# Kernel optimization log

Measured on AMD Instinct MI355X. Metric: run time of the kernel, lower is better.

## Reference

```python
"""Hybrid decoder trunk: macaron SwiGLU FFNs around a Hymba-style parallel-head-group token mixer.

Each layer (pre-RMSNorm, plain residual adds):
  x = x + 1/2 * SwiGLU_1(RMSNorm(x))
  x = x + W_out [ PoolMixer(A) | ForgettingAttention(B) | ConformerConv(C) ](RMSNorm(x) @ W_in)
  x = x + 1/2 * SwiGLU_2(RMSNorm(x))
followed by one final RMSNorm.

Inputs : x (BATCH, SEQ, D_MODEL) float32 plus per-layer parameters stacked on a leading DEPTH axis.
Output : (BATCH, SEQ, D_MODEL) float32.
All token mixers are causal (position t reads positions <= t).
"""
import math
import jax, jax.numpy as jnp
from jax import lax

D_MODEL = 1024
BATCH = 4
SEQ = 8192
DEPTH = 2

D_MIX = D_MODEL
D_FF = 2816
NORM_EPS = 1e-6

POOL_WINDOWS = (2, 4, 8, 16)
POOL_GROUPS = len(POOL_WINDOWS)
POOL_GROUP_DIM = 64
POOL_WIDTH = POOL_GROUPS * POOL_GROUP_DIM

ATTN_HEADS = 8
HEAD_DIM = 64
ATTN_WIDTH = ATTN_HEADS * HEAD_DIM
Q_BLOCK = 128

CONV_WIDTH_CH = D_MIX - POOL_WIDTH - ATTN_WIDTH
CONV_KERNEL = 31

IN_COLS = POOL_WIDTH + 3 * ATTN_WIDTH + ATTN_HEADS + 2 * CONV_WIDTH_CH


def rms_norm(x, g):
    x32 = x.astype(jnp.float32)
    y = x32 * lax.rsqrt(jnp.mean(x32 * x32, axis=-1, keepdims=True) + NORM_EPS)
    return (y * g.astype(jnp.float32)).astype(x.dtype)


def layer_norm(x, g, b):
    x32 = x.astype(jnp.float32)
    mu = jnp.mean(x32, axis=-1, keepdims=True)
    xc = x32 - mu
    var = jnp.mean(xc * xc, axis=-1, keepdims=True)
    y = xc * lax.rsqrt(var + NORM_EPS)
    return (y * g.astype(jnp.float32) + b.astype(jnp.float32)).astype(x.dtype)


def swiglu(h, w_gate, w_up, w_down):
    return (jax.nn.silu(h @ w_gate) * (h @ w_up)) @ w_down


def causal_window_mean(u, w):
    """Trailing mean over the last w positions (fewer at the start), cumulative-sum form. u: (B,S,C)."""
    S = u.shape[1]
    u32 = u.astype(jnp.float32)
    cs = jnp.cumsum(u32, axis=1)
    lagged = jnp.pad(cs, ((0, 0), (w, 0), (0, 0)))[:, :S]
    count = jnp.minimum(jnp.arange(S) + 1, w).astype(jnp.float32)
    return ((cs - lagged) / count[None, :, None]).astype(u.dtype)


def pool_mixer(u, pool_w, pool_scale):
    """u: (B,S,POOL_WIDTH) -> (B,S,POOL_WIDTH). Group g: mean over trailing window w_g minus token, per-group linear, per-channel scale."""
    B, S, _ = u.shape
    ug = u.reshape(B, S, POOL_GROUPS, POOL_GROUP_DIM)
    pooled = jnp.stack(
        [causal_window_mean(ug[:, :, g], w) - ug[:, :, g] for g, w in enumerate(POOL_WINDOWS)],
        axis=2)
    mixed = jnp.einsum('bsgc,gcd->bsgd', pooled, pool_w)
    return mixed.reshape(B, S, POOL_WIDTH) * pool_scale


def forgetting_attention(q, k, v, z_f, forget_bias):
    """q,k,v: (B,S,H,Dh); z_f: (B,S,H) forget-gate logits. logit[t,s] = q.k/sqrt(d) + F[t] - F[s], F = cumsum log f."""
    B, S, H, Dh = q.shape
    n_blk = S // Q_BLOCK
    scale = 1.0 / math.sqrt(Dh)
    log_f = jax.nn.log_sigmoid(z_f.astype(jnp.float32) + forget_bias.astype(jnp.float32))
    F = jnp.cumsum(log_f, axis=1).transpose(0, 2, 1)
    qh = q.transpose(0, 2, 1, 3)
    kh = k.transpose(0, 2, 1, 3)
    vh = v.transpose(0, 2, 1, 3)
    q_blocks = qh.reshape(B, H, n_blk, Q_BLOCK, Dh).transpose(2, 0, 1, 3, 4)
    F_blocks = F.reshape(B, H, n_blk, Q_BLOCK).transpose(2, 0, 1, 3)
    k_pos = jnp.arange(S)

    def one_block(args):
        q_i, F_i, i = args
        s = jnp.einsum('bhqd,bhkd->bhqk', q_i, kh).astype(jnp.float32) * scale
        s = s + F_i[..., None] - F[:, :, None, :]
        q_pos = i * Q_BLOCK + jnp.arange(Q_BLOCK)
        mask = k_pos[None, :] <= q_pos[:, None]
        s = jnp.where(mask[None, None], s, -jnp.inf)
        p = jax.nn.softmax(s, axis=-1)
        return jnp.einsum('bhqk,bhkd->bhqd', p.astype(vh.dtype), vh)

    out = lax.map(one_block, (q_blocks, F_blocks, jnp.arange(n_blk)))
    return out.transpose(1, 0, 3, 2, 4).reshape(B, S, H * Dh)


def conformer_conv(h_glu, conv_w, conv_b, ln_g, ln_b):
    """h_glu: (B,S,2C) pointwise-projected input. GLU -> causal depthwise conv (31) -> LayerNorm -> swish.
    The closing pointwise projection is the C-rows of the shared output projection."""
    a, g = jnp.split(h_glu, 2, axis=-1)
    u = a * jax.nn.sigmoid(g)
    y = lax.conv_general_dilated(
        u, conv_w[:, None, :].astype(u.dtype), window_strides=(1,),
        padding=[(CONV_KERNEL - 1, 0)], dimension_numbers=('NWC', 'WIO', 'NWC'),
        feature_group_count=CONV_WIDTH_CH) + conv_b
    return jax.nn.silu(layer_norm(y, ln_g, ln_b))


def token_mixer(h, w_in, pool_w, pool_scale, forget_bias, conv_w, conv_b, conv_ln_g, conv_ln_b, w_out):
    B, S, _ = h.shape
    p = h @ w_in
    o = 0
    u_pool = p[..., o:o + POOL_WIDTH]; o += POOL_WIDTH
    q = p[..., o:o + ATTN_WIDTH]; o += ATTN_WIDTH
    k = p[..., o:o + ATTN_WIDTH]; o += ATTN_WIDTH
    v = p[..., o:o + ATTN_WIDTH]; o += ATTN_WIDTH
    z_f = p[..., o:o + ATTN_HEADS]; o += ATTN_HEADS
    h_glu = p[..., o:o + 2 * CONV_WIDTH_CH]
    shp = (B, S, ATTN_HEADS, HEAD_DIM)
    y_a = pool_mixer(u_pool, pool_w, pool_scale)
    y_b = forgetting_attention(q.reshape(shp), k.reshape(shp), v.reshape(shp), z_f, forget_bias)
    y_c = conformer_conv(h_glu, conv_w, conv_b, conv_ln_g, conv_ln_b)
    return jnp.concatenate([y_a, y_b, y_c], axis=-1) @ w_out


def setup_inputs(seed: int = 0) -> dict:
    key = jax.random.key(seed)
    ks = jax.random.split(key, 24)

    def nrm(k, shape, scale):
        return jax.random.normal(k, shape, jnp.float32) * scale

    def gain(k, shape):
        return 1.0 + 0.02 * jax.random.normal(k, shape, jnp.float32)

    L = DEPTH
    return {
        "x": nrm(ks[0], (BATCH, SEQ, D_MODEL), 1.0),
        "ffn1_norm": gain(ks[1], (L, D_MODEL)),
        "ffn1_w_gate": nrm(ks[2], (L, D_MODEL, D_FF), D_MODEL ** -0.5),
        "ffn1_w_up": nrm(ks[3], (L, D_MODEL, D_FF), D_MODEL ** -0.5),
        "ffn1_w_down": nrm(ks[4], (L, D_FF, D_MODEL), D_FF ** -0.5),
        "mix_norm": gain(ks[5], (L, D_MODEL)),
        "w_in": nrm(ks[6], (L, D_MODEL, IN_COLS), D_MODEL ** -0.5),
        "pool_w": nrm(ks[7], (L, POOL_GROUPS, POOL_GROUP_DIM, POOL_GROUP_DIM), POOL_GROUP_DIM ** -0.5),
        "pool_scale": gain(ks[8], (L, POOL_WIDTH)),
        "forget_bias": 2.0 + 0.1 * jax.random.normal(ks[9], (L, ATTN_HEADS), jnp.float32),
        "conv_w": nrm(ks[10], (L, CONV_KERNEL, CONV_WIDTH_CH), CONV_KERNEL ** -0.5),
        "conv_b": nrm(ks[11], (L, CONV_WIDTH_CH), 0.02),
        "conv_ln_g": gain(ks[12], (L, CONV_WIDTH_CH)),
        "conv_ln_b": nrm(ks[13], (L, CONV_WIDTH_CH), 0.02),
        "w_out": nrm(ks[14], (L, D_MIX, D_MODEL), D_MIX ** -0.5),
        "ffn2_norm": gain(ks[15], (L, D_MODEL)),
        "ffn2_w_gate": nrm(ks[16], (L, D_MODEL, D_FF), D_MODEL ** -0.5),
        "ffn2_w_up": nrm(ks[17], (L, D_MODEL, D_FF), D_MODEL ** -0.5),
        "ffn2_w_down": nrm(ks[18], (L, D_FF, D_MODEL), D_FF ** -0.5),
        "final_norm": gain(ks[19], (D_MODEL,)),
    }


def reference(x, ffn1_norm, ffn1_w_gate, ffn1_w_up, ffn1_w_down, mix_norm, w_in, pool_w, pool_scale,
              forget_bias, conv_w, conv_b, conv_ln_g, conv_ln_b, w_out, ffn2_norm, ffn2_w_gate,
              ffn2_w_up, ffn2_w_down, final_norm):
    for l in range(DEPTH):
        x = x + 0.5 * swiglu(rms_norm(x, ffn1_norm[l]), ffn1_w_gate[l], ffn1_w_up[l], ffn1_w_down[l])
        x = x + token_mixer(rms_norm(x, mix_norm[l]), w_in[l], pool_w[l], pool_scale[l], forget_bias[l],
                            conv_w[l], conv_b[l], conv_ln_g[l], conv_ln_b[l], w_out[l])
        x = x + 0.5 * swiglu(rms_norm(x, ffn2_norm[l]), ffn2_w_gate[l], ffn2_w_up[l], ffn2_w_down[l])
    return rms_norm(x, final_norm)
```

## Files before the change

kernel.hip:

```cpp
#include <hip/hip_runtime.h>
#include <hip/hip_cooperative_groups.h>
#include <hip/hip_bf16.h>
#include <cstdio>
#include <cstdint>
#include <cmath>
namespace cg = cooperative_groups;
namespace pg8 {
#define PG8_LAS __attribute__((address_space(3)))
typedef unsigned short bf16_t;
typedef short bf16x8 __attribute__((ext_vector_type(8)));
typedef float f32x4 __attribute__((ext_vector_type(4)));
typedef unsigned u32x4 __attribute__((ext_vector_type(4)));
constexpr int BM = 256, BK = 64, HALF = 128, HTB = HALF * BK * 2  , STAGE_BYTES = 8 * HTB, NXCD = 8, WGM = 8;

__host__ __device__ __forceinline__ int lds_byte(int r, int c) { const int st = (r >> 4) * 2 + (c >> 5), rr = r & 15, cc = c & 31, ob = rr * 64 + cc * 2; return st * 1024 + (ob ^ (((ob >> 9) & 1) << 5)); }
__host__ __device__ __forceinline__ void stage_rc(int b, int& R, int& C) { const int st = b / 1024, sb = b % 1024, swz = sb ^ (((sb >> 9) & 1) << 5); R = (st >> 1) * 16 + swz / 64; C = (st & 1) * 32 + (swz % 64) / 2; }
__host__ __device__ __forceinline__ int perm32(int rho) { const int n = rho >> 4, i = rho & 15; return 8 * (i >> 2) + 4 * n + (i & 3); }

struct Unit { int pm, pn; };
struct Gemm { const bf16_t* A; const bf16_t* Bt; int M, N, K; };

struct StaticOrder {
    int nM, nN, nwg, G, c;
    __host__ __device__ void init(int M, int N, int G_, int c_) { nM = M / BM; nN = N / BM; nwg = nM * nN; G = G_; c = c_; }
// ... 407 lines not shown
  WAIT_BAR(3);
  qkt(pA0,pA1,Kbase,qr,r32,hi);asm volatile("s_nop 15\n\ts_nop 7":"+v"(pA0),"+v"(pA1));CMASK(pA0,pA1,0);
  START(pA0,pA1);
  _Pragma("unroll") for(int r=0;r<16;++r)pA1[r]=__builtin_amdgcn_exp2f(pA1[r]);
  FINIT(pB0,pB1,1);
  WAIT_BAR(0);
  DMA_K(3,0);DMA_V(1,SLOTB);
  ROT();
  kload8(kf,kp0+sl_cur);
  WAIT_BAR(2);
  s16x4 vlo[8],vhi[8]; u32x4 pw0,pw1,pw2,pw3;
  #define PKW(P,B) cvtpk_s(P[B],P[B+1])
  #define PAF(k) __builtin_bit_cast(bf16x8,pw##k)
  #define VFR(i) (bf16x8){vlo[i][0],vlo[i][1],vlo[i][2],vlo[i][3],vhi[i][0],vhi[i][1],vhi[i][2],vhi[i][3]}
  #define PIN(x) asm volatile("":"+v"(x))
  #define MX3(a,b,c) __builtin_fmaxf(__builtin_fmaxf((a),(b)),(c))
  #define GAPA(MF,A0,A1,A2,A3,W0,W1,PW) do{ MF; sacc+=A0; sacc+=A1; sacc+=A2; sacc+=A3; PIN(sacc); W0; W1; PIN(PW); SBAR(); }while(0)
  #define EX(v) __builtin_amdgcn_exp2f(v)
  #define GAPB(MF,X,B) do{ MF; X[B]=EX(X[B]); X[B+1]=EX(X[B+1]); X[B+2]=EX(X[B+2]); X[B+3]=EX(X[B+3]); PIN(X); SBAR(); }while(0)
  #define VRD(i) do{ vlo[i]=vtr(vp_+(((i)>>2)*4096+((i)&3)*1024)); vhi[i]=vtr(vp_+(((i)>>2)*4096+((i)&3)*1024+512)); }while(0)
  #define KRD(G,j) do{ if(G){ kload2(kf,kp0+sl_next,j); SBAR(); } }while(0)
  #define STEP(C0,C1,P0,P1,t,GK,GV,GL) do{ SBAR(); \
    const lds_cptr vp_=vp0+sl_prev; \
    VRD(0); SBAR(); float sacc=(P0[0]+P0[1]); \
    GAPA(C0=__builtin_amdgcn_mfma_f32_32x32x16_bf16(kf[0],qr[0],C0,0,0,0),   P0[2],P0[3],P0[4],P0[5],     pw0[0]=PKW(P0,0), pw0[1]=PKW(P0,2), pw0); \
    VRD(4); SBAR(); GAPA(C1=__builtin_amdgcn_mfma_f32_32x32x16_bf16(kf[1],qr[0],C1,0,0,0),   P0[6],P0[7],P0[8],P0[9],     pw0[2]=PKW(P0,4), pw0[3]=PKW(P0,6), pw0); \
    VRD(1); SBAR(); GAPA(C0=__builtin_amdgcn_mfma_f32_32x32x16_bf16(kf[2],qr[1],C0,0,0,0),   P0[10],P0[11],P0[12],P0[13], pw1[0]=PKW(P0,8), pw1[1]=PKW(P0,10), pw1); \
    VRD(5); SBAR(); GAPA(C1=__builtin_amdgcn_mfma_f32_32x32x16_bf16(kf[3],qr[1],C1,0,0,0),   P0[14],P0[15],P1[0],P1[1],   pw1[2]=PKW(P0,12),pw1[3]=PKW(P0,14), pw1); \
    VRD(2); SBAR(); GAPA(C0=__builtin_amdgcn_mfma_f32_32x32x16_bf16(kf[4],qr[2],C0,0,0,0),   P1[2],P1[3],P1[4],P1[5],     pw2[0]=PKW(P1,0), pw2[1]=PKW(P1,2), pw2); \
    VRD(6); SBAR(); GAPA(C1=__builtin_amdgcn_mfma_f32_32x32x16_bf16(kf[5],qr[2],C1,0,0,0),   P1[6],P1[7],P1[8],P1[9],     pw2[2]=PKW(P1,4), pw2[3]=PKW(P1,6), pw2); \
    VRD(3); SBAR(); GAPA(C0=__builtin_amdgcn_mfma_f32_32x32x16_bf16(kf[6],qr[3],C0,0,0,0),   P1[10],P1[11],P1[12],P1[13], pw3[0]=PKW(P1,8), pw3[1]=PKW(P1,10), pw3); \
    VRD(7); SBAR(); GAPA(C1=__builtin_amdgcn_mfma_f32_32x32x16_bf16(kf[7],qr[3],C1,0,0,0),   P1[14],P1[15],0.f,0.f,       pw3[2]=PKW(P1,12),pw3[3]=PKW(P1,14), pw3); \
    l_reg+=sacc; \
    if(GK){DMA_K((t)+3,sl_cur);} if(GV){DMA_V((t)+1,sl_next);} \
    CMASK(C0,C1,t); \
    { float a=MX3(C0[0],C0[1],C1[0]),b=MX3(C0[2],C0[3],C1[1]); a=MX3(a,C1[2],C1[3]); \
      _Pragma("unroll") for(int r=4;r<16;r+=4){a=MX3(a,C0[r],C0[r+1]);b=MX3(b,C0[r+2],C0[r+3]);a=MX3(a,C1[r],C1[r+1]);b=MX3(b,C1[r+2],C1[r+3]);} \
      float rm=__builtin_fmaxf(a,b); { auto rr=__builtin_amdgcn_permlane32_swap(__float_as_uint(rm),__float_as_uint(rm),false,false); rm=__builtin_fmaxf(__uint_as_float(rr[0]),__uint_as_float(rr[1])); } \
      resc=false; \
      if(__builtin_expect(__any(rm>(float)THRL),0)){ const float dl=__builtin_fmaxf(rm,0.f); mhat+=dl; \
        _Pragma("unroll") for(int r=0;r<16;++r){C0[r]-=dl;C1[r]-=dl;} \
        const float f=__builtin_amdgcn_exp2f(-dl); l_reg*=f; if(hi==0)wsf[r32]=f; resc=true; } } \
    SBAR(); \
    GAPB(o[0]=__builtin_amdgcn_mfma_f32_32x32x16_bf16(PAF(0),VFR(0),o[0],0,0,0), C0,0); \
    GAPB(o[1]=__builtin_amdgcn_mfma_f32_32x32x16_bf16(PAF(0),VFR(4),o[1],0,0,0), C0,4); \
    KRD(GL,0); GAPB(o[0]=__builtin_amdgcn_mfma_f32_32x32x16_bf16(PAF(1),VFR(1),o[0],0,0,0), C0,8); \
    KRD(GL,1); GAPB(o[1]=__builtin_amdgcn_mfma_f32_32x32x16_bf16(PAF(1),VFR(5),o[1],0,0,0), C0,12); \
    KRD(GL,2); GAPB(o[0]=__builtin_amdgcn_mfma_f32_32x32x16_bf16(PAF(2),VFR(2),o[0],0,0,0), C1,0); \
    KRD(GL,3); GAPB(o[1]=__builtin_amdgcn_mfma_f32_32x32x16_bf16(PAF(2),VFR(6),o[1],0,0,0), C1,4); \
    GAPB(o[0]=__builtin_amdgcn_mfma_f32_32x32x16_bf16(PAF(3),VFR(3),o[0],0,0,0), C1,8); \
    GAPB(o[1]=__builtin_amdgcn_mfma_f32_32x32x16_bf16(PAF(3),VFR(7),o[1],0,0,0), C1,12); \
    if(GL){ FINIT(P0,P1,(t)+1); } \
    }while(0)
  #define ENDW(tt) do{ if((tt)+3<NT){WAIT_BAR(2);} else if((tt)+2<NT){WAIT_BAR(1);} else {WAIT_BAR(0);} }while(0)
  int t=1;
  for(;t<=3&&t+1<NT;t+=2){
    STEP(pB0,pB1,pA0,pA1,t,(t+3<NT),(t+1<NT),(t+1<NT));       ENDW(t);   RESC(); ROT();
    STEP(pA0,pA1,pB0,pB1,t+1,(t+4<NT),(t+2<NT),(t+2<NT));     ENDW(t+1); RESC(); ROT();
  }
  #undef CMASK
  #define CMASK(P0,P1,t) do{}while(0)
  for(;t+5<NT;t+=2){
    STEP(pB0,pB1,pA0,pA1,t,true,true,true);     WAIT_BAR(2); RESC(); ROT();
    STEP(pA0,pA1,pB0,pB1,t+1,true,true,true);   WAIT_BAR(2); RESC(); ROT();
  }
  for(;t+1<NT;t+=2){
    STEP(pB0,pB1,pA0,pA1,t,(t+3<NT),(t+1<NT),(t+1<NT));       ENDW(t);   RESC(); ROT();
    STEP(pA0,pA1,pB0,pB1,t+1,(t+4<NT),(t+2<NT),(t+2<NT));     ENDW(t+1); RESC(); ROT();
  }
  #undef CMASK
  #define CMASK(P0,P1,t) do{int jb_=3-(t); if(jb_>=0)cmask(P0,P1,jb_,qrel,hi);}while(0)
  STEP(pB0,pB1,pA0,pA1,NT-1,false,false,false); RESC();
  { float sacc=pB0[0]+pB0[1]; _Pragma("unroll") for(int r=2;r<16;++r)sacc+=pB0[r]; _Pragma("unroll") for(int r=0;r<16;++r)sacc+=pB1[r]; l_reg+=sacc;
    pw0=(u32x4){PKW(pB0,0),PKW(pB0,2),PKW(pB0,4),PKW(pB0,6)};pw1=(u32x4){PKW(pB0,8),PKW(pB0,10),PKW(pB0,12),PKW(pB0,14)};pw2=(u32x4){PKW(pB1,0),PKW(pB1,2),PKW(pB1,4),PKW(pB1,6)};pw3=(u32x4){PKW(pB1,8),PKW(pB1,10),PKW(pB1,12),PKW(pB1,14)};
    SBAR(); pv(o,vb0+sl_cur,PAF(0),PAF(1),PAF(2),PAF(3)); }
  #undef PKW
  #undef PAF
  #undef VFR
  #undef PIN
  #undef MX3
  #undef GAPA
  #undef GAPB
  #undef EX
  #undef VRD
  #undef KRD
  #undef STEP
  #undef ENDW
  #undef FINIT
  {auto rr=__builtin_amdgcn_permlane32_swap(__float_as_uint(l_reg),__float_as_uint(l_reg),false,false);l_reg=__uint_as_float(rr[0])+__uint_as_float(rr[1]);}
  if(hi==0)wsf[32+r32]=l_reg;asm volatile("s_waitcnt lgkmcnt(0)":::"memory");
  float rli[16];
  #pragma unroll
  for(int r=0;r<16;++r)rli[r]=__builtin_amdgcn_rcpf(wsf[32+crow(r,hi)]);
  bf16*Ow=O+(rowbase+q0+wid*QBLK)*PO+OCOL+h*D;
  { bf16*stg=(bf16*)(shm+LDS_OST)+wid*2048;
    #pragma unroll
    for(int r=0;r<16;++r){const int orow=crow(r,hi);
      #pragma unroll
      for(int d0=0;d0<2;++d0)stg[orow*64+d0*32+r32]=__float2bfloat16(o[d0][r]*rli[r]);}
    asm volatile("s_waitcnt lgkmcnt(0)":::"memory");
    #pragma unroll
    for(int i=0;i<4;++i){const int row=i*8+(lane>>3),ch=lane&7; const u32x4 v=*(const u32x4*)(stg+row*64+ch*8); ATTN_STORE16(Ow+(long)row*PO+ch*8,v);} }
  asm volatile("s_waitcnt lgkmcnt(0)\n\ts_barrier":::"memory");
  #undef DMA_K
  #undef DMA_V
  #undef CMASK
  #undef START
  #undef RESC
  #undef ROT
}
constexpr int ATTN_LDS_BYTES=LDS_BYTES;
#undef SBAR
#undef WAIT_BAR
}
constexpr int NWAVES = 8;
#ifndef MK_PER_PHASE
#define MK_PER_PHASE 0
#endif
#ifndef MK_USE_CG
#define MK_USE_CG 0
#endif
constexpr int BATCH = 4, SEQ = 8192, D = 1024, FF = 2816, DEPTH = 2, NH = 8;
constexpr int M = BATCH * SEQ;
constexpr int NGU = 2 * FF;
constexpr int NWIN = 2560;
constexpr int IN_COLS = 2312;
constexpr size_t MiB = 1u << 20;
constexpr size_t WS_CTL = 0, CTL_ZERO_BYTES = 64 * 1024;
constexpr size_t WS_SS = 1 * MiB;
constexpr size_t WS_LF = 3 * MiB;
constexpr size_t WS_W = 4 * MiB, W_LAYER = 40 * MiB;
constexpr size_t W_GU1 = 0, W_D1 = 11 * MiB, W_WIN = 16 * MiB + 512 * 1024, W_WOUT = 21 * MiB + 512 * 1024, W_GU2 = 23 * MiB + 512 * 1024, W_D2 = 34 * MiB + 512 * 1024;
constexpr size_t WS_XB = 84 * MiB;
constexpr size_t WS_R = 148 * MiB;
constexpr size_t WS_UP = WS_R, WS_Q = WS_R + 16 * MiB, WS_K = WS_R + 48 * MiB, WS_V = WS_R + 80 * MiB, WS_CU = WS_R + 112 * MiB, WS_Y = WS_R + 128 * MiB;
constexpr size_t WS_END = WS_R + 192 * MiB;
static_assert((size_t)M * FF * 2 <= 192 * MiB && (size_t)NGU * D * 2 == 11 * MiB && (size_t)D * FF * 2 == 5 * MiB + 512 * 1024 && (size_t)NWIN * D * 2 == 5 * MiB, "d_ws map");
constexpr int CW_KMAX = 256;
constexpr int CW_BAR = 1024;
constexpr int RING_OFF = 0, RING_BYTES = 131072;
constexpr int LDSCTL_OFF = RING_BYTES, MISC_OFF = LDSCTL_OFF + 320;
constexpr int LDS_BYTES = 147456;
static_assert(attn_body::ATTN_LDS_BYTES <= RING_BYTES && pg8::STAGE_BYTES <= RING_BYTES, "LDS map");

#define GAS __attribute__((address_space(1)))
#define LAS __attribute__((address_space(3)))
typedef unsigned short bf16;
typedef unsigned v4u __attribute__((ext_vector_type(4)));
typedef unsigned v2u __attribute__((ext_vector_type(2)));
typedef float f32x4 __attribute__((ext_vector_type(4)));
#define RLX_AGENT __ATOMIC_RELAXED, __HIP_MEMORY_SCOPE_AGENT
#define LDS_WAIT() asm volatile("s_waitcnt lgkmcnt(0)" ::: "memory")
__device__ __forceinline__ unsigned f2bf(float f) { unsigned u = __builtin_bit_cast(unsigned, f); return (u + 0x7fffu + ((u >> 16) & 1u)) >> 16; }
__device__ __forceinline__ unsigned pk2(float lo, float hi) { return f2bf(lo) | (f2bf(hi) << 16); }
__device__ __forceinline__ float bflo(unsigned w) { return __builtin_bit_cast(float, w << 16); }
__device__ __forceinline__ float bfhi(unsigned w) { return __builtin_bit_cast(float, w & 0xffff0000u); }
__device__ __forceinline__ float wave_sum(float v) {
#pragma unroll
    for (int o = 1; o < 64; o <<= 1) v += __shfl_xor(v, o);
    return v;
}
#define XB_TMO      128
#define XB_XCNT(j)  (256  + 64 * (j))
#define XB_XSUB(j)  (1280 + 64 * (j))
#define XB_XGEN(j)  (2304 + 64 * (j))
#define XB_TOP      3328
#define XB_TOPGEN   3392
#define XCD_BAR_WORDS 3456
#define XB_SPIN_CAP (1u << 18)

__device__ __forceinline__ unsigned xb_ld(unsigned* p)              { return __hip_atomic_load(p, __ATOMIC_RELAXED, __HIP_MEMORY_SCOPE_AGENT); }
__device__ __forceinline__ unsigned xb_add(unsigned* p, unsigned v) { return __hip_atomic_fetch_add(p, v, __ATOMIC_RELAXED, __HIP_MEMORY_SCOPE_AGENT); }
__device__ __forceinline__ unsigned xb_xcc_id() { return (unsigned)__builtin_amdgcn_s_getreg((3 << 11) | 20) & 0xFu; }
#define XB_SPIN(cond, bar) do { unsigned _sp = 0; while (cond) { __builtin_amdgcn_s_sleep(1); \
    if ((++_sp & 255u) == 0u) { if (xb_ld(&(bar)[XB_TMO])) break; if (_sp > XB_SPIN_CAP) { atomicAdd(&(bar)[XB_TMO], 1u); break; } } } } while (0)

struct XcdBarrier {
    unsigned* bar; unsigned x;
    volatile LAS unsigned* st;
};

__device__ __forceinline__ XcdBarrier xcd_barrier_post(unsigned* bar, volatile LAS unsigned* st) {
    XcdBarrier b; b.bar = bar; b.x = xb_xcc_id(); b.st = st;
    if (threadIdx.x == 0) (void)xb_add(&bar[XB_XCNT(b.x)], 1u);
    return b;
}
__device__ __forceinline__ void xcd_barrier_complete(unsigned* bar, unsigned x, unsigned& nloc, unsigned& nx) {
    const unsigned G = gridDim.x * gridDim.y * gridDim.z;
    unsigned sum, cnt, mine, sp = 0u;
    for (;;) {
        sum = 0u; cnt = 0u; mine = 0u;
#pragma unroll
        for (unsigned j = 0; j < 16; ++j) { const unsigned c = xb_ld(&bar[XB_XCNT(j)]); sum += c; cnt += (c > 0u) ? 1u : 0u; mine = (j == x) ? c : mine; }
        if (sum == G) break;
        __builtin_amdgcn_s_sleep(1);
        if ((++sp & 255u) == 0u) { if (xb_ld(&bar[XB_TMO])) break; if (sp > XB_SPIN_CAP) { atomicAdd(&bar[XB_TMO], 1u); break; } }
    }
    nloc = mine > 0u ? mine : 1u; nx = cnt > 0u ? cnt : 1u;
}

__device__ __forceinline__ void xcd_barrier(const XcdBarrier& b) {
    asm volatile("s_waitcnt vmcnt(0)" ::: "memory");
    __syncthreads();
    if (threadIdx.x == 0) {
        unsigned* bar = b.bar;
        __builtin_amdgcn_s_waitcnt(0);
        unsigned nloc = b.st[0], nx = b.st[1];
        if (nloc == 0u) { xcd_barrier_complete(bar, b.x, nloc, nx); b.st[0] = nloc; b.st[1] = nx; }
        const unsigned old = xb_add(&bar[XB_XSUB(b.x)], 1u);
        const unsigned gen = old / nloc;
        if (old + 1u == (gen + 1u) * nloc) {
            __builtin_amdgcn_fence(__ATOMIC_RELEASE, "agent");
            asm volatile("s_waitcnt vmcnt(0)" ::: "memory");
            const unsigned og = xb_add(&bar[XB_TOP], 1u);
            const unsigned tg = og / nx;
            if (og + 1u == (tg + 1u) * nx) xb_add(&bar[XB_TOPGEN], 1u);
            else XB_SPIN(xb_ld(&bar[XB_TOPGEN]) == tg, bar);
            __builtin_amdgcn_fence(__ATOMIC_ACQUIRE, "agent");
            xb_add(&bar[XB_XGEN(b.x)], 1u);
            asm volatile("s_waitcnt vmcnt(0)" ::: "memory");
        } else {
            XB_SPIN(xb_ld(&bar[XB_XGEN(b.x)]) == gen, bar);
            __builtin_amdgcn_fence(__ATOMIC_ACQUIRE, "agent");
            asm volatile("s_waitcnt vmcnt(0)" ::: "memory");
        }
    }
    __syncthreads();
}
__device__ __forceinline__ void tr_item(const float* W, int N, int col0, int ncols, int k0, const float* gain, bf16* WT, int K, int drow0, LAS float* scr, int lane) {
    const int c = lane & 31; float tv[32];
    const float* wp = W + (size_t)(k0 + (lane >> 5)) * N + col0 + (c < ncols ? c : 0); const float gsel = (c < ncols) ? 1.f : 0.f;
#pragma unroll
    for (int i = 0; i < 32; ++i) tv[i] = wp[(size_t)(2 * i) * N];
    if (gain) {
#pragma unroll
        for (int i = 0; i < 32; ++i) tv[i] *= gain[k0 + 2 * i + (lane >> 5)]; }
#pragma unroll
    for (int i = 0; i < 32; ++i) scr[(2 * i + (lane >> 5)) * 33 + c] = tv[i] * gsel;
    LDS_WAIT(); asm volatile("" ::: "memory");
    const int c8 = lane & 7;
#pragma unroll
    for (int j = 0; j < 4; ++j) { const int n = (lane >> 3) + 8 * j; const LAS float* s = scr + (8 * c8) * 33 + n;
        v4u o; o.x = pk2(s[0 * 33], s[1 * 33]); o.y = pk2(s[2 * 33], s[3 * 33]); o.z = pk2(s[4 * 33], s[5 * 33]); o.w = pk2(s[6 * 33], s[7 * 33]);
        *(GAS v4u*)(WT + (size_t)(drow0 + n) * K + k0 + 8 * c8) = o; }
    LDS_WAIT(); asm volatile("" ::: "memory");
}
struct Args { const float* in[20]; float* out; unsigned char* ws; int ph_lo, ph_hi; };
#define PIn Args
__device__ __forceinline__ void p0_prologue(const PIn& P, unsigned char* ws, LAS unsigned char* lds, int vcu, int G, int wave, int lane) {
    { int t_ = threadIdx.x; asm volatile("" : "+v"(t_)); lane = t_ & 63; wave = __builtin_amdgcn_readfirstlane(t_ >> 6); }
    LAS float* scr = (LAS float*)(lds + RING_OFF + wave * 16384);
    const int gw = vcu * NWAVES + wave, NGW = G * NWAVES;
    constexpr int I_G = (D / 64) * (FF / 32), I_DN = (FF / 64) * (D / 32), I_IN = (D / 64) * 73, I_OUT = 12 * (D / 32);
    constexpr int PER_LAYER = 6 * I_G + I_IN + I_OUT;
    static_assert(I_G == I_DN, "item counts");
    for (int it = gw; it < DEPTH * PER_LAYER; it += NGW) {
        const int l = it / PER_LAYER; int r = it - l * PER_LAYER;
        unsigned char* wl = ws + WS_W + (size_t)l * W_LAYER;
        if (r < 3 * I_G || r >= 3 * I_G + I_IN + I_OUT) {
            const bool second = r >= 3 * I_G; if (second) r -= 3 * I_G + I_IN + I_OUT;
            const int which = r / I_G; r -= which * I_G;
            const float* nrm = (second ? P.in[15] : P.in[1]) + (size_t)l * D;
            if (which < 2) { const float* W = (second ? (which ? P.in[17] : P.in[16]) : (which ? P.in[3] : P.in[2])) + (size_t)l * D * FF; const int kb = r / (FF / 32), nb = r % (FF / 32), n0 = 32 * nb;
                tr_item(W, FF, n0, 32, 64 * kb, nrm, (bf16*)(wl + (second ? W_GU2 : W_GU1)), D, 256 * (n0 >> 7) + (n0 & 127) + 128 * which, scr, lane); }
            else { const float* W = (second ? P.in[18] : P.in[4]) + (size_t)l * FF * D; const int kb = r / (D / 32), nb = r % (D / 32);
                tr_item(W, D, 32 * nb, 32, 64 * kb, nullptr, (bf16*)(wl + (second ? W_D2 : W_D1)), FF, 32 * nb, scr, lane); }
            continue;
        }
        r -= 3 * I_G;
        if (r < I_IN) {
            const float* W = P.in[6] + (size_t)l * D * IN_COLS; const float* nrm = P.in[5] + (size_t)l * D; const int kb = r / 73, nb = r % 73;
            int col0, ncols = 32, drow0;
            if (nb < 56) { col0 = 32 * nb; drow0 = 32 * nb; }
            else if (nb < 64) { const int j = 32 * (nb - 56); col0 = 1800 + j; drow0 = 1792 + 256 * (j >> 7) + (j & 127); }
            else if (nb < 72) { const int j = 32 * (nb - 64); col0 = 2056 + j; drow0 = 1792 + 256 * (j >> 7) + 128 + (j & 127); }
            else { col0 = 1792; ncols = 8; drow0 = 2304; }
            tr_item(W, IN_COLS, col0, ncols, 64 * kb, nrm, (bf16*)(wl + W_WIN), D, drow0, scr, lane);
            continue;
        }
        r -= I_IN;
        { const float* W = P.in[14] + (size_t)l * D * D; const int kb = r / (D / 32), nb = r % (D / 32);
          tr_item(W, D, 32 * nb, 32, 256 + 64 * kb, nullptr, (bf16*)(wl + W_WOUT), D, 32 * nb, scr, lane); }
    }
    { const int gt = gw * 64 + lane, NT_ = NGW * 64;
      for (int e = gt; e < DEPTH * D * 256; e += NT_) { const int l = e / (D * 256), r = e - l * (D * 256), n = r >> 8, k = r & 255, g = k >> 6, c = k & 63;
          const float* pw = P.in[7] + ((size_t)((l * 4 + g) * 64 + c)) * 64; const float* ps = P.in[8] + (size_t)l * 256 + 64 * g; const float* wo = P.in[14] + (size_t)l * D * D + (size_t)(64 * g) * D + n;
          float s = 0.f;
#pragma unroll 8
          for (int d = 0; d < 64; ++d) s += pw[d] * ps[d] * wo[(size_t)d * D];
          ((bf16*)(ws + WS_W + (size_t)l * W_LAYER + W_WOUT))[(size_t)n * D + k] = (bf16)f2bf(s); } }
    { const float* x = P.in[0]; bf16* XB = (bf16*)(ws + WS_XB); float* SS = (float*)(ws + WS_SS);
      for (int m0 = gw * 4; m0 < M; m0 += NGW * 4) { f32x4 v[4][4];
#pragma unroll
          for (int q = 0; q < 4; ++q) { const GAS f32x4* xr = (const GAS f32x4*)(x + (size_t)(m0 + q) * D) + lane;
#pragma unroll
              for (int j = 0; j < 4; ++j) v[q][j] = xr[64 * j]; }
#pragma unroll
          for (int q = 0; q < 4; ++q) { const int m = m0 + q; float s = 0.f;
#pragma unroll
              for (int j = 0; j < 4; ++j) s += (v[q][j].x * v[q][j].x + v[q][j].y * v[q][j].y) + (v[q][j].z * v[q][j].z + v[q][j].w * v[q][j].w);
              s = wave_sum(s);
              GAS unsigned long long* o8 = (GAS unsigned long long*)(XB + (size_t)m * D) + lane;
#pragma unroll
              for (int j = 0; j < 4; ++j) o8[64 * j] = (unsigned long long)pk2(v[q][j].x, v[q][j].y) | ((unsigned long long)pk2(v[q][j].z, v[q][j].w) << 32);
              if (lane < 16) SS[(size_t)m * 16 + lane] = lane == 0 ? s : 0.f; } } }
}
__device__ __forceinline__ f32x4 unpk4(v2u v) { return (f32x4){bflo(v.x), bfhi(v.x), bflo(v.y), bfhi(v.y)}; }
__device__ __forceinline__ void mix_local(LAS unsigned char* lds, int vcu, int G, const bf16* UP, const bf16* CU, bf16* Y, const float* cw, const float* cb, const float* lg, const float* lb) {
    int t_ = threadIdx.x; asm volatile("" : "+v"(t_)); const int lane = t_ & 63, wave = __builtin_amdgcn_readfirstlane(t_ >> 6);
    LAS float* wl = (LAS float*)(lds + RING_OFF);
    for (int i = wave * 64 + lane; i < 31 * 256; i += NWAVES * 64) wl[i] = cw[i];
    __syncthreads();
    const int grp = lane >> 4, wwin = 2 << grp;
#pragma unroll 1
    for (int un = vcu * NWAVES + wave; un < M / 16; un += G * NWAVES) {
        const int row0 = un * 16, t0 = row0 & (SEQ - 1);
#ifndef NO_POOL
#pragma unroll 1
        for (int pg = 0; pg < 2; ++pg) {
            const int rb = row0 + 8 * pg, tb = t0 + 8 * pg;
            v2u r[23];
#pragma unroll
            for (int k = 0; k < 23; ++k) { const bool in = tb - 15 + k >= 0; const unsigned msk = in ? 0xffffffffu : 0u; const bf16* rp = UP + (size_t)(in ? rb - 15 + k : rb) * 256; r[k] = *(const GAS v2u*)(rp + 4 * lane); r[k].x &= msk; r[k].y &= msk; }
            f32x4 S = {0.f, 0.f, 0.f, 0.f};
#pragma unroll
            for (int k = 0; k < 16; ++k) { const f32x4 f = unpk4(r[15 - k]); if (k < wwin) S += f; }
#pragma unroll
            for (int i = 0; i < 8; ++i) {
                const f32x4 cur = unpk4(r[15 + i]);
                if (i > 0) { const v2u o = (grp == 0) ? r[15 + i - 2] : (grp == 1) ? r[15 + i - 4] : (grp == 2) ? r[15 + i - 8] : r[15 + i - 16]; S += cur - unpk4(o); }
                const int t = tb + i, cnt = (t + 1 < wwin) ? t + 1 : wwin;
                const f32x4 p = S * (1.0f / (float)cnt) - cur;
                v2u o2; o2.x = pk2(p[0], p[1]); o2.y = pk2(p[2], p[3]); *(GAS v2u*)(Y + (size_t)(rb + i) * D + 4 * lane) = o2;
            }
        }
#endif
#ifndef NO_CONV
        asm volatile("" ::: "memory");
#pragma unroll 1
        for (int gi = 0; gi < 2; ++gi) {
            const int rb = row0 + 8 * gi, tb = t0 + 8 * gi;
            f32x4 acc[8]; { const f32x4 cb4 = *(const f32x4*)(cb + 4 * lane);
#pragma unroll
            for (int i = 0; i < 8; ++i) acc[i] = cb4; }
#pragma unroll
            for (int hf = 0; hf < 2; ++hf) {
                constexpr int JN[2] = {16, 15}; const int jlo = 16 * hf;
                f32x4 wv[16];
#pragma unroll
                for (int j = 0; j < 16; ++j) if (j < JN[hf]) wv[j] = *(const LAS f32x4*)(wl + (jlo + j) * 256 + 4 * lane);
#pragma unroll
                for (int rr = 0; rr < 23; ++rr) { const int r = jlo + rr;
                    if (rr < JN[hf] + 7) {
                        const bool in = tb - 30 + r >= 0; const unsigned msk = in ? 0xffffffffu : 0u; const bf16* rp = CU + (size_t)(in ? rb - 30 + r : rb) * 256; v2u v = *(const GAS v2u*)(rp + 4 * lane); v.x &= msk; v.y &= msk;
                        const f32x4 f = unpk4(v);
#pragma unroll
                        for (int i = 0; i < 8; ++i) { const int j = rr - i; if (j >= 0 && j < JN[hf]) acc[i] += wv[j] * f; }
                    } }
                asm volatile("" ::: "memory");
            }
            const f32x4 g4 = *(const f32x4*)(lg + 4 * lane), b4 = *(const f32x4*)(lb + 4 * lane);
#pragma unroll
            for (int i = 0; i < 8; ++i) { const f32x4 a = acc[i];
                const float mean = wave_sum((a[0] + a[1]) + (a[2] + a[3])) * (1.0f / 256.0f); const f32x4 d = a - mean;
                const float var = wave_sum((d[0] * d[0] + d[1] * d[1]) + (d[2] * d[2] + d[3] * d[3])) * (1.0f / 256.0f); const float rs = 1.0f / sqrtf(var + 1e-6f);
                const f32x4 yn = d * rs * g4 + b4; f32x4 o4;
#pragma unroll
                for (int q = 0; q < 4; ++q) o4[q] = yn[q] * pg8::sigm(yn[q]);
                v2u o; o.x = pk2(o4[0], o4[1]); o.y = pk2(o4[2], o4[3]); *(GAS v2u*)(Y + (size_t)(rb + i) * D + 768 + 4 * lane) = o; }
        }
#endif
    }
    __syncthreads();
}
__device__ __forceinline__ void final_norm(float* X, const bf16* XB, const float* SS, const float* g, int vcu, int G, int wave, int lane) {
    { int t_ = threadIdx.x; asm volatile("" : "+v"(t_)); lane = t_ & 63; wave = __builtin_amdgcn_readfirstlane(t_ >> 6); }
    const int gw = vcu * NWAVES + wave, NGW = G * NWAVES;
    f32x4 gv[4];
#pragma unroll
    for (int j = 0; j < 4; ++j) gv[j] = *((const f32x4*)g + lane + 64 * j);
    for (int m0 = gw * 2; m0 < M; m0 += NGW * 2) {
        v2u v[2][4]; float ri[2];
#pragma unroll
        for (int q = 0; q < 2; ++q) { const GAS v2u* xr = (const GAS v2u*)(XB + (size_t)(m0 + q) * D) + lane;
#pragma unroll
            for (int j = 0; j < 4; ++j) v[q][j] = xr[64 * j]; ri[q] = pg8::row_rinv(SS, m0 + q); }
#pragma unroll
        for (int q = 0; q < 2; ++q) { GAS f32x4* orow = (GAS f32x4*)(X + (size_t)(m0 + q) * D) + lane;
#pragma unroll
            for (int j = 0; j < 4; ++j) orow[64 * j] = unpk4(v[q][j]) * ri[q] * gv[j]; } }
}

constexpr int RT_OFF = LDSCTL_OFF + 1024;
static_assert(RT_OFF + 4096 <= LDS_BYTES, "LDS map");
__device__ __forceinline__ const LAS float* fill_rinv(LAS unsigned char* lds, const pg8::StaticOrder& S, const float* SS) {
    int tid_ = threadIdx.x; asm volatile("" : "+v"(tid_));
    LAS float* rt = (LAS float*)(lds + RT_OFF);
    pg8::Unit u; int sp0 = -1, sp1 = -1, sp2 = -1, sp3 = -1; bool ok = true;
    for (int i = 0; S.next(i, u); ++i) { const int sl = (u.pm >> 3) & 3; const int cur = sl == 0 ? sp0 : sl == 1 ? sp1 : sl == 2 ? sp2 : sp3;
        if (cur != u.pm) { if (cur != -1) ok = false;
            if (sl == 0) sp0 = u.pm; else if (sl == 1) sp1 = u.pm; else if (sl == 2) sp2 = u.pm; else sp3 = u.pm;
            if (tid_ < 256) rt[sl * 256 + tid_] = pg8::row_rinv(SS, u.pm * 256 + tid_); } }
    __syncthreads();
    return ok ? (const LAS float*)rt : (const LAS float*)nullptr;
}
constexpr int N_PHASES = 2 + 7 * DEPTH;

__global__ void __launch_bounds__(NWAVES * 64, 2) mk_fwd(Args args) {
    extern __shared__ __attribute__((aligned(16))) unsigned char lds_raw[];
    LAS unsigned char* lds = (LAS unsigned char*)lds_raw;
    volatile LAS unsigned* MISC = (volatile LAS unsigned*)(lds + MISC_OFF);
    const int tid = threadIdx.x, lane = tid & 63, wave = __builtin_amdgcn_readfirstlane(tid >> 6);
    const int G = gridDim.x; const int bx = blockIdx.x; const int vcu = (G % 8 == 0) ? (bx % 8) * (G / 8) + bx / 8 : bx;
    unsigned char* ws = args.ws;
    cg::grid_group grid = cg::this_grid();
    for (int u = tid; u < (LDS_BYTES - LDSCTL_OFF) / 4; u += NWAVES * 64) ((LAS unsigned*)(lds + LDSCTL_OFF))[u] = 0u;
    __syncthreads();
#if !MK_USE_CG
    XcdBarrier bar = xcd_barrier_post((unsigned*)(ws + WS_CTL) + CW_BAR, MISC + 8);
#define GRID_BAR() xcd_barrier(bar)
#else
#define GRID_BAR() grid.sync()
#endif
    const int lo = args.ph_lo, hi = args.ph_hi;
#define IN(k) (lo <= (k) && (k) < hi)
#define SEAM(k) do { if (IN(k) && IN((k) + 1)) GRID_BAR(); } while (0)
    float* X = args.out;
    bf16* XB = (bf16*)(ws + WS_XB); float* SS = (float*)(ws + WS_SS); float* LF2 = (float*)(ws + WS_LF);
    bf16* HB = (bf16*)(ws + WS_R); bf16* UP = (bf16*)(ws + WS_UP); bf16* QB_ = (bf16*)(ws + WS_Q); bf16* KB = (bf16*)(ws + WS_K); bf16* VB = (bf16*)(ws + WS_V);
    bf16* CUB = (bf16*)(ws + WS_CU); bf16* YB = (bf16*)(ws + WS_Y);

    if (IN(0)) {
#ifndef REP_P0
#define REP_P0 1
#endif
        for (int rep_ = 0; rep_ < REP_P0; ++rep_) { p0_prologue(args, ws, lds, vcu, G, wave, lane); __syncthreads(); }
        __syncthreads();
        if (IN(1)) GRID_BAR();
        if (hi < 0) grid.sync();
    }
#pragma unroll 1
    for (int l = 0; l < DEPTH; ++l) {
        const int p0 = 1 + 7 * l;
        unsigned char* wl = ws + WS_W + (size_t)l * W_LAYER;
#pragma unroll 1
        for (int f = 0; f < 2; ++f) {
            const int pa = p0 + 5 * f;
            if (IN(pa)) {
                pg8::Gemm g{XB, (const bf16*)(wl + (f ? W_GU2 : W_GU1)), M, NGU, D}; pg8::StaticOrder S; S.init(M, NGU, G, bx);
                pg8::EpiGLU E{HB, FF, SS, fill_rinv(lds, S, SS)};
#ifndef REP_GLU
#define REP_GLU 1
#endif
                for (int rep_ = 0; rep_ < REP_GLU; ++rep_) pg8::gemm_phase<pg8::EpiGLU, pg8::StaticOrder, true, true>(lds + RING_OFF, g, S, E);
            }
            SEAM(pa);
            if (IN(pa + 1)) {
                pg8::Gemm g{HB, (const bf16*)(wl + (f ? W_D2 : W_D1)), M, D, FF}; pg8::StaticOrder S; S.init(M, D, G, bx);
                { pg8::EpiRes<false, false> E{nullptr, nullptr, XB, SS, 0.5f}; pg8::gemm_phase<pg8::EpiRes<false, false>, pg8::StaticOrder, true, true>(lds + RING_OFF, g, S, E); }
            }
            SEAM(pa + 1);
            if (f == 0) {
                if (IN(p0 + 2)) {
                    pg8::Gemm g{XB, (const bf16*)(wl + W_WIN), M, NWIN, D}; pg8::StaticOrder S; S.init(M, NWIN, G, bx);
                    pg8::EpiWin E{UP, QB_, KB, VB, CUB, LF2, SS, args.in[9] + (size_t)l * NH, attn_body::C2, SEQ, (unsigned*)(ws + WS_CTL) + CW_KMAX + 32 * l, fill_rinv(lds, S, SS)};
#ifndef REP_WIN
#define REP_WIN 1
#endif
                    for (int rep_ = 0; rep_ < REP_WIN; ++rep_) pg8::gemm_phase<pg8::EpiWin, pg8::StaticOrder, true, true>(lds + RING_OFF, g, S, E);
                }
                SEAM(p0 + 2);
                if (IN(p0 + 3)) {
#ifndef REP_MIX
#define REP_MIX 1
#endif
                  for (int rep_ = 0; rep_ < REP_MIX; ++rep_) {
#ifndef DIS_MIX
                    mix_local(lds, vcu, G, UP, CUB, YB, args.in[10] + (size_t)l * 31 * 256, args.in[11] + (size_t)l * 256, args.in[12] + (size_t)l * 256, args.in[13] + (size_t)l * 256);
#endif
#ifndef DIS_ATTN
                    for (int v = vcu; v < 256; v += G) { const int bh = v >> 3, s = v & 7;
                        attn_body::attn_scan(bh / NH, bh % NH, LF2, (char*)lds_raw + RING_OFF);
#pragma unroll 1
                        for (int i = 0; i < 4; ++i) { const int qb = (i == 0) ? s : (i == 1) ? 15 - s : (i == 2) ? 16 + s : 31 - s;
                            attn_body::attn_unit<8>(bh / NH, bh % NH, qb, (const attn_body::bf16*)QB_, (const attn_body::bf16*)KB, (const attn_body::bf16*)VB, (attn_body::bf16*)YB, LF2, (const unsigned*)(ws + WS_CTL) + CW_KMAX + 32 * l, (char*)lds_raw + RING_OFF); } }
#endif
                  }
                }
                SEAM(p0 + 3);
                if (IN(p0 + 4)) {
                    pg8::Gemm g{YB, (const bf16*)(wl + W_WOUT), M, D, D}; pg8::StaticOrder S; S.init(M, D, G, bx);
                    pg8::EpiRes<false, false> E{nullptr, nullptr, XB, SS, 1.0f};
                    pg8::gemm_phase<pg8::EpiRes<false, false>, pg8::StaticOrder, true, true>(lds + RING_OFF, g, S, E);
                }
                SEAM(p0 + 4);
            }
        }
    }
    if (IN(N_PHASES - 1)) final_norm(X, XB, SS, args.in[19], vcu, G, wave, lane);
#undef IN
#undef SEAM
}

extern "C" void kernel_launch(void* const* d_in, const int* in_sizes, int n_in, void* d_out, int out_size, void* d_ws, size_t ws_size, hipStream_t stream) {
    static int grid = 0;
    if (grid == 0) {
        if (n_in != 20 || in_sizes[0] != M * D || out_size != M * D || ws_size < WS_END) { fprintf(stderr, "kernel_launch: unexpected shapes (n_in %d, in0 %d, out %d, ws %zu); nothing launched\n", n_in, n_in > 0 ? in_sizes[0] : -1, out_size, ws_size); grid = -1; return; }
        int dev = 0, cus = 0, per_cu = 0;
        if (hipGetDevice(&dev) != hipSuccess || hipDeviceGetAttribute(&cus, hipDeviceAttributeMultiprocessorCount, dev) != hipSuccess) { grid = -1; return; }
        if (hipFuncSetAttribute((const void*)mk_fwd, hipFuncAttributeMaxDynamicSharedMemorySize, LDS_BYTES) != hipSuccess) { fprintf(stderr, "kernel_launch: hipFuncSetAttribute failed\n"); grid = -1; return; }
        if (hipOccupancyMaxActiveBlocksPerMultiprocessor(&per_cu, (const void*)mk_fwd, NWAVES * 64, LDS_BYTES) != hipSuccess || per_cu < 1) per_cu = 1;
        (void)hipGetLastError();
        grid = cus;
    }
    if (grid < 0) return;
    (void)hipMemsetAsync((char*)d_ws + WS_CTL, 0, CTL_ZERO_BYTES, stream);
    Args a{};
    for (int i = 0; i < 20; ++i) a.in[i] = (const float*)d_in[i];
    a.out = (float*)d_out; a.ws = (unsigned char*)d_ws;
#if MK_PER_PHASE
    for (int p = 0; p < N_PHASES; ++p) { a.ph_lo = p; a.ph_hi = p + 1; void* kargs[] = {&a};
        hipError_t e = hipLaunchCooperativeKernel((const void*)mk_fwd, dim3(grid), dim3(NWAVES * 64), kargs, LDS_BYTES, stream);
        if (e != hipSuccess) { fprintf(stderr, "kernel_launch: cooperative launch %d failed: %s\n", p, hipGetErrorString(e)); break; } }
#else
// ... 6 lines not shown
```

Baseline: 2.738 ms.

## Batch all pool/conv row loads up front and use DPP wave reductions in mixer

The local mixer now issues all pool rows (31) and conv rows (46) for a 16-row unit in one batch before computing, instead of reloading overlapping windows per 8-row half. The conv input window is kept in registers and shifted between halves. The change also vectorises the conv-weight LDS fill, replaces the shuffle-based wave_sum with DPP row reductions plus readlanes, and swaps the software bf16 pack, division and sqrt for hardware convert, rcp and rsq. This is meant to cut redundant global loads and exposed load latency, at the cost of much higher register pressure and possible occupancy loss or spills. The approximate rcp/rsq and the pack routine may also change rounding slightly.

```diff
diff --git a/kernel.hip b/kernel.hip
--- a/kernel.hip
+++ b/kernel.hip
@@ -583,13 +583,16 @@
 #define RLX_AGENT __ATOMIC_RELAXED, __HIP_MEMORY_SCOPE_AGENT
 #define LDS_WAIT() asm volatile("s_waitcnt lgkmcnt(0)" ::: "memory")
 __device__ __forceinline__ unsigned f2bf(float f) { unsigned u = __builtin_bit_cast(unsigned, f); return (u + 0x7fffu + ((u >> 16) & 1u)) >> 16; }
-__device__ __forceinline__ unsigned pk2(float lo, float hi) { return f2bf(lo) | (f2bf(hi) << 16); }
+__device__ __forceinline__ unsigned pk2(float lo, float hi) { return pg8::cvt_pk_bf16(lo, hi); }
 __device__ __forceinline__ float bflo(unsigned w) { return __builtin_bit_cast(float, w << 16); }
 __device__ __forceinline__ float bfhi(unsigned w) { return __builtin_bit_cast(float, w & 0xffff0000u); }
-__device__ __forceinline__ float wave_sum(float v) {
-#pragma unroll
-    for (int o = 1; o < 64; o <<= 1) v += __shfl_xor(v, o);
-    return v;
+template <int CTRL> __device__ __forceinline__ float dpp_mov(float x) { return __builtin_bit_cast(float, __builtin_amdgcn_update_dpp(0, __builtin_bit_cast(int, x), CTRL, 0xf, 0xf, false)); }
+__device__ __forceinline__ float wave_sum(float x) {
+    x += dpp_mov<0x128>(x); x += dpp_mov<0x124>(x); x += dpp_mov<0x122>(x); x += dpp_mov<0x121>(x);
+    const int xi = __builtin_bit_cast(int, x);
+    const float r0 = __builtin_bit_cast(float, __builtin_amdgcn_readlane(xi, 0)), r1 = __builtin_bit_cast(float, __builtin_amdgcn_readlane(xi, 16));
+    const float r2 = __builtin_bit_cast(float, __builtin_amdgcn_readlane(xi, 32)), r3 = __builtin_bit_cast(float, __builtin_amdgcn_readlane(xi, 48));
+    return (r0 + r1) + (r2 + r3);
 }
 #define XB_TMO      128
 #define XB_XCNT(j)  (256  + 64 * (j))
@@ -740,40 +743,42 @@
 __device__ __forceinline__ void mix_local(LAS unsigned char* lds, int vcu, int G, const bf16* UP, const bf16* CU, bf16* Y, const float* cw, const float* cb, const float* lg, const float* lb) {
     int t_ = threadIdx.x; asm volatile("" : "+v"(t_)); const int lane = t_ & 63, wave = __builtin_amdgcn_readfirstlane(t_ >> 6);
     LAS float* wl = (LAS float*)(lds + RING_OFF);
-    for (int i = wave * 64 + lane; i < 31 * 256; i += NWAVES * 64) wl[i] = cw[i];
+    { f32x4 tv[4];
+#pragma unroll
+      for (int q = 0; q < 4; ++q) { const int i = wave * 64 + lane + q * NWAVES * 64; tv[q] = *((const f32x4*)cw + (i < 1984 ? i : 0)); }
+#pragma unroll
+      for (int q = 0; q < 4; ++q) { const int i = wave * 64 + lane + q * NWAVES * 64; if (i < 1984) *((LAS f32x4*)wl + i) = tv[q]; } }
     __syncthreads();
-    const int grp = lane >> 4, wwin = 2 << grp;
+    const int grp = lane >> 4, wwin = 2 << grp; const unsigned lane8 = 8u * (unsigned)lane;
 #pragma unroll 1
     for (int un = vcu * NWAVES + wave; un < M / 16; un += G * NWAVES) {
         const int row0 = un * 16, t0 = row0 & (SEQ - 1);
-#ifndef NO_POOL
-#pragma unroll 1
-        for (int pg = 0; pg < 2; ++pg) {
-            const int rb = row0 + 8 * pg, tb = t0 + 8 * pg;
-            v2u r[23];
-#pragma unroll
-            for (int k = 0; k < 23; ++k) { const bool in = tb - 15 + k >= 0; const unsigned msk = in ? 0xffffffffu : 0u; const bf16* rp = UP + (size_t)(in ? rb - 15 + k : rb) * 256; r[k] = *(const GAS v2u*)(rp + 4 * lane); r[k].x &= msk; r[k].y &= msk; }
+        v2u pr[31], cr[46];
+#pragma unroll
+        for (int k = 0; k < 31; ++k) { const bool in = t0 - 15 + k >= 0; const unsigned msk = in ? 0xffffffffu : 0u; const bf16* rp = UP + (size_t)(in ? row0 - 15 + k : row0) * 256; pr[k] = *(const GAS v2u*)((const GAS char*)rp + lane8); pr[k].x &= msk; pr[k].y &= msk; }
+#pragma unroll
+        for (int k = 0; k < 46; ++k) { const bool in = t0 - 30 + k >= 0; const unsigned msk = in ? 0xffffffffu : 0u; const bf16* rp = CU + (size_t)(in ? row0 - 30 + k : row0) * 256; cr[k] = *(const GAS v2u*)((const GAS char*)rp + lane8); cr[k].x &= msk; cr[k].y &= msk; }
+        __builtin_amdgcn_sched_barrier(0);
+        {
             f32x4 S = {0.f, 0.f, 0.f, 0.f};
 #pragma unroll
-            for (int k = 0; k < 16; ++k) { const f32x4 f = unpk4(r[15 - k]); if (k < wwin) S += f; }
-#pragma unroll
-            for (int i = 0; i < 8; ++i) {
-                const f32x4 cur = unpk4(r[15 + i]);
-                if (i > 0) { const v2u o = (grp == 0) ? r[15 + i - 2] : (grp == 1) ? r[15 + i - 4] : (grp == 2) ? r[15 + i - 8] : r[15 + i - 16]; S += cur - unpk4(o); }
-                const int t = tb + i, cnt = (t + 1 < wwin) ? t + 1 : wwin;
-                const f32x4 p = S * (1.0f / (float)cnt) - cur;
-                v2u o2; o2.x = pk2(p[0], p[1]); o2.y = pk2(p[2], p[3]); *(GAS v2u*)(Y + (size_t)(rb + i) * D + 4 * lane) = o2;
+            for (int k = 0; k < 16; ++k) { const f32x4 f = unpk4(pr[15 - k]); if (k < wwin) S += f; }
+#pragma unroll
+            for (int i = 0; i < 16; ++i) {
+                const f32x4 cur = unpk4(pr[15 + i]);
+                if (i > 0) { const v2u o = (grp == 0) ? pr[15 + i - 2] : (grp == 1) ? pr[15 + i - 4] : (grp == 2) ? pr[15 + i - 8] : pr[15 + i - 16]; S += cur - unpk4(o); }
+                const int t = t0 + i, cnt = (t + 1 < wwin) ? t + 1 : wwin;
+                const f32x4 p = S * __builtin_amdgcn_rcpf((float)cnt) - cur;
+                v2u o2; o2.x = pg8::cvt_pk_bf16(p[0], p[1]); o2.y = pg8::cvt_pk_bf16(p[2], p[3]); *(GAS v2u*)(Y + (size_t)(row0 + i) * D + 4 * lane) = o2;
             }
         }
-#endif
-#ifndef NO_CONV
-        asm volatile("" ::: "memory");
+        __builtin_amdgcn_sched_barrier(0);
+        const f32x4 cb4 = *(const f32x4*)(cb + 4 * lane), g4 = *(const f32x4*)(lg + 4 * lane), b4 = *(const f32x4*)(lb + 4 * lane);
 #pragma unroll 1
         for (int gi = 0; gi < 2; ++gi) {
-            const int rb = row0 + 8 * gi, tb = t0 + 8 * gi;
-            f32x4 acc[8]; { const f32x4 cb4 = *(const f32x4*)(cb + 4 * lane);
-#pragma unroll
-            for (int i = 0; i < 8; ++i) acc[i] = cb4; }
+            f32x4 acc[8];
+#pragma unroll
+            for (int i = 0; i < 8; ++i) acc[i] = cb4;
 #pragma unroll
             for (int hf = 0; hf < 2; ++hf) {
                 constexpr int JN[2] = {16, 15}; const int jlo = 16 * hf;
@@ -781,26 +786,24 @@
 #pragma unroll
                 for (int j = 0; j < 16; ++j) if (j < JN[hf]) wv[j] = *(const LAS f32x4*)(wl + (jlo + j) * 256 + 4 * lane);
 #pragma unroll
-                for (int rr = 0; rr < 23; ++rr) { const int r = jlo + rr;
-                    if (rr < JN[hf] + 7) {
-                        const bool in = tb - 30 + r >= 0; const unsigned msk = in ? 0xffffffffu : 0u; const bf16* rp = CU + (size_t)(in ? rb - 30 + r : rb) * 256; v2u v = *(const GAS v2u*)(rp + 4 * lane); v.x &= msk; v.y &= msk;
-                        const f32x4 f = unpk4(v);
-#pragma unroll
-                        for (int i = 0; i < 8; ++i) { const int j = rr - i; if (j >= 0 && j < JN[hf]) acc[i] += wv[j] * f; }
-                    } }
-                asm volatile("" ::: "memory");
+                for (int rr = 0; rr < 23; ++rr) if (rr < JN[hf] + 7) {
+                    const f32x4 f = unpk4(cr[jlo + rr]);
+#pragma unroll
+                    for (int i = 0; i < 8; ++i) { const int j = rr - i; if (j >= 0 && j < JN[hf]) acc[i] += wv[j] * f; } }
+                __builtin_amdgcn_sched_barrier(0);
             }
-            const f32x4 g4 = *(const f32x4*)(lg + 4 * lane), b4 = *(const f32x4*)(lb + 4 * lane);
 #pragma unroll
             for (int i = 0; i < 8; ++i) { const f32x4 a = acc[i];
                 const float mean = wave_sum((a[0] + a[1]) + (a[2] + a[3])) * (1.0f / 256.0f); const f32x4 d = a - mean;
-                const float var = wave_sum((d[0] * d[0] + d[1] * d[1]) + (d[2] * d[2] + d[3] * d[3])) * (1.0f / 256.0f); const float rs = 1.0f / sqrtf(var + 1e-6f);
+                const float var = wave_sum((d[0] * d[0] + d[1] * d[1]) + (d[2] * d[2] + d[3] * d[3])) * (1.0f / 256.0f); const float rs = __builtin_amdgcn_rsqf(var + 1e-6f);
                 const f32x4 yn = d * rs * g4 + b4; f32x4 o4;
 #pragma unroll
                 for (int q = 0; q < 4; ++q) o4[q] = yn[q] * pg8::sigm(yn[q]);
-                v2u o; o.x = pk2(o4[0], o4[1]); o.y = pk2(o4[2], o4[3]); *(GAS v2u*)(Y + (size_t)(rb + i) * D + 768 + 4 * lane) = o; }
+                v2u o; o.x = pg8::cvt_pk_bf16(o4[0], o4[1]); o.y = pg8::cvt_pk_bf16(o4[2], o4[3]); *(GAS v2u*)(Y + (size_t)(row0 + 8 * gi + i) * D + 768 + 4 * lane) = o; }
+#pragma unroll
+            for (int k = 0; k < 38; ++k) cr[k] = cr[k + 8];
+            __builtin_amdgcn_sched_barrier(0);
         }
-#endif
     }
     __syncthreads();
 }
```

Result: no change. 2.727 ms (-0.4%).
